# Optimization experiments

Hardware: AMD Instinct MI355X
Metric: run time of the kernel (lower is better)

The kernel has to match this reference:

```python
"""Hybrid streaming-encoder trunk: DEPTH layers, each a single adaLN-conditioned,
pre-RMSNormed mixer sub-layer. Two parallel token-mixer branches (short gated
causal convolution, differential attention with QK-norm + rotary under a
block-causal chunk mask) read the same normalised input. Each branch has a
Mamba-style SiLU gate path and is projected to D_MODEL. The branches are merged
by per-channel sigmoid gates computed from the input, followed by one output
projection and an adaLN-gated residual add.

Inputs:  x (BATCH, SEQ, D_MODEL) float32, c (BATCH, D_MODEL) float32,
         per-layer parameters stacked on a leading DEPTH axis.
Output:  (BATCH, SEQ, D_MODEL)
"""
import math
import jax, jax.numpy as jnp
from jax import lax

D_MODEL = 2048
BATCH = 1
SEQ = 8192
DEPTH = 4

CHUNK = 64
Q_BLOCK = 128
D_CONV = 1024
CONV_WIDTH = 3
N_HEADS = 8
HEAD_DIM = 64
V_DIM = 2 * HEAD_DIM
D_ATTN = N_HEADS * V_DIM
ROPE_THETA = 10000.0
EPS = 1e-6
LAMBDA_STD = 0.1
D_IN = 4 * D_CONV + 4 * D_ATTN + 2 * D_MODEL


def rms_norm(x, g):
    xf = x.astype(jnp.float32)
    y = xf * lax.rsqrt(jnp.mean(xf * xf, axis=-1, keepdims=True) + EPS)
    return (y * g.astype(jnp.float32)).astype(x.dtype)


def split_columns(p, sizes):
    outs, start = [], 0
    for s in sizes:
        outs.append(p[..., start:start + s])
        start += s
    return outs


def rope(x, pos):
    half = HEAD_DIM // 2
    inv = ROPE_THETA ** (-jnp.arange(half, dtype=jnp.float32) / half)
    ang = pos.astype(jnp.float32)[:, None] * inv[None, :]
    cos = jnp.cos(ang)[None, :, None, None, :]
    sin = jnp.sin(ang)[None, :, None, None, :]
    xf = x.astype(jnp.float32)
    x1, x2 = xf[..., :half], xf[..., half:]
    out = jnp.concatenate([x1 * cos - x2 * sin, x2 * cos + x1 * sin], axis=-1)
    return out.astype(x.dtype)


def short_conv_branch(u, b_gate, c_gate, z, conv_w, w_out):
    v = c_gate * u
    y = lax.conv_general_dilated(
        v, conv_w[:, None, :], window_strides=(1,),
        padding=((CONV_WIDTH - 1, 0),),
        dimension_numbers=("NWC", "WIO", "NWC"),
        feature_group_count=D_CONV)
    return (b_gate * y * jax.nn.silu(z)) @ w_out


def diff_attention(q, k, v, lam, lambda_init, subln_g):
    bsz, seq = q.shape[0], q.shape[1]
    scale = HEAD_DIM ** -0.5
    k_chunk = jnp.arange(seq) // CHUNK

    def block(i):
        start = i * Q_BLOCK
        qb = lax.dynamic_slice_in_dim(q, start, Q_BLOCK, axis=1)
        s = jnp.einsum("bqhcd,bkhcd->bhcqk", qb, k,
                       preferred_element_type=jnp.float32) * scale
        q_chunk = (start + jnp.arange(Q_BLOCK)) // CHUNK
        mask = k_chunk[None, :] <= q_chunk[:, None]
        s = jnp.where(mask, s, -jnp.inf)
        p = jax.nn.softmax(s, axis=-1)
        a = p[:, :, 0] - lam * p[:, :, 1]
        return jnp.einsum("bhqk,bkhe->bqhe", a.astype(v.dtype), v)

    out = lax.map(block, jnp.arange(seq // Q_BLOCK))
    out = jnp.moveaxis(out, 0, 1).reshape(bsz, seq, N_HEADS, V_DIM)
    out = rms_norm(out, subln_g) * (1.0 - lambda_init)
    return out.reshape(bsz, seq, D_ATTN)


def setup_inputs(seed: int = 0) -> dict:
    key = jax.random.key(seed)
    ks = jax.random.split(key, 18)
    f32 = jnp.float32
    n = lambda k, shape, s: jax.random.normal(k, shape, f32) * s
    return {
        "x": n(ks[0], (BATCH, SEQ, D_MODEL), 1.0),
        "c": n(ks[1], (BATCH, D_MODEL), 1.0),
        "ada_w": n(ks[2], (DEPTH, D_MODEL, 3 * D_MODEL), D_MODEL ** -0.5),
        "ada_b": n(ks[3], (DEPTH, 3 * D_MODEL), 0.01),
        "norm_g": 1.0 + n(ks[4], (DEPTH, D_MODEL), 0.01),
        "w_in": n(ks[5], (DEPTH, D_MODEL, D_IN), D_MODEL ** -0.5),
        "conv_w": n(ks[6], (DEPTH, CONV_WIDTH, D_CONV), CONV_WIDTH ** -0.5),
        "w_conv_out": n(ks[7], (DEPTH, D_CONV, D_MODEL), D_CONV ** -0.5),
        "q_norm_g": 1.0 + n(ks[8], (DEPTH, HEAD_DIM), 0.01),
        "k_norm_g": 1.0 + n(ks[9], (DEPTH, HEAD_DIM), 0.01),
        "lam_q1": n(ks[10], (DEPTH, HEAD_DIM), LAMBDA_STD),
        "lam_k1": n(ks[11], (DEPTH, HEAD_DIM), LAMBDA_STD),
        "lam_q2": n(ks[12], (DEPTH, HEAD_DIM), LAMBDA_STD),
        "lam_k2": n(ks[13], (DEPTH, HEAD_DIM), LAMBDA_STD),
        "subln_g": 1.0 + n(ks[14], (DEPTH, V_DIM), 0.01),
        "w_attn_out": n(ks[15], (DEPTH, D_ATTN, D_MODEL), D_ATTN ** -0.5),
        "w_o": n(ks[16], (DEPTH, D_MODEL, D_MODEL), D_MODEL ** -0.5),
    }


def reference(x, c, ada_w, ada_b, norm_g, w_in, conv_w, w_conv_out, q_norm_g, k_norm_g,
              lam_q1, lam_k1, lam_q2, lam_k2, subln_g, w_attn_out, w_o):
    bsz, seq = x.shape[0], x.shape[1]
    pos = jnp.arange(seq)
    c_act = jax.nn.silu(c)
    sizes = [D_CONV] * 4 + [D_ATTN] * 4 + [D_MODEL] * 2
    for l in range(DEPTH):
        mod = c_act @ ada_w[l] + ada_b[l]
        shift, scale, gate = jnp.split(mod, 3, axis=-1)
        h = rms_norm(x, norm_g[l]) * (1.0 + scale[:, None, :]) + shift[:, None, :]

        proj = h @ w_in[l]
        u, bg, cg, za, q, k, v, zb, ga, gb = split_columns(proj, sizes)

        y_conv = short_conv_branch(u, bg, cg, za, conv_w[l], w_conv_out[l])

        q = rope(rms_norm(q.reshape(bsz, seq, N_HEADS, 2, HEAD_DIM), q_norm_g[l]), pos)
        k = rope(rms_norm(k.reshape(bsz, seq, N_HEADS, 2, HEAD_DIM), k_norm_g[l]), pos)
        v = v.reshape(bsz, seq, N_HEADS, V_DIM)
        lambda_init = 0.8 - 0.6 * math.exp(-0.3 * l)
        lam = (jnp.exp(jnp.sum(lam_q1[l].astype(jnp.float32) * lam_k1[l].astype(jnp.float32)))
               - jnp.exp(jnp.sum(lam_q2[l].astype(jnp.float32) * lam_k2[l].astype(jnp.float32)))
               + lambda_init)
        o_attn = diff_attention(q, k, v, lam, lambda_init, subln_g[l])
        y_attn = (o_attn * jax.nn.silu(zb)) @ w_attn_out[l]

        merged = jax.nn.sigmoid(ga) * y_conv + jax.nn.sigmoid(gb) * y_attn
        x = x + gate[:, None, :] * (merged @ w_o[l])
    return x
```

## Files before the change

kernel.hip:

```cpp
#include <hip/hip_runtime.h>
#include <hip/hip_cooperative_groups.h>
#include <cstdio>
#include <cstdint>
namespace cg = cooperative_groups;
#ifndef REP_PRO
#define REP_PRO 1
#endif
#ifndef REP_NORM
#define REP_NORM 1
#endif
#ifndef REP_INPROJ
#define REP_INPROJ 1
#endif
#ifndef REP_ATT
#define REP_ATT 1
#endif
#ifndef REP_MERGE
#define REP_MERGE 1
#endif
#ifndef MK_MULTI
#define MK_MULTI 0
#endif
namespace pg8 {
#define PG8_LAS __attribute__((address_space(3)))
// ... 4 lines not shown
constexpr int BM = 256, BK = 64, HALF = 128, HTB = HALF * BK * 2  , STAGE_BYTES = 8 * HTB, NXCD = 8, WGM = 8;

__host__ __device__ __forceinline__ int lds_byte(int r, int c) { const int st = (r >> 4) * 2 + (c >> 5), rr = r & 15, cc = c & 31, ob = rr * 64 + cc * 2; return st * 1024 + (ob ^ (((ob >> 9) & 1) << 5)); }
__host__ __device__ __forceinline__ void stage_rc(int b, int& R, int& C) { const int st = b / 1024, sb = b % 1024, swz = sb ^ (((sb >> 9) & 1) << 5); R = (st >> 1) * 16 + swz / 64; C = (st & 1) * 32 + (swz % 64) / 2; }
__host__ __device__ __forceinline__ int perm32(int rho) { const int n = rho >> 4, i = rho & 15; return 8 * (i >> 2) + 4 * n + (i & 3); }

struct Unit { int pm, pn; };
struct Gemm { const bf16_t* A; const bf16_t* Bt; int M, N, K; };

struct StaticOrder {
    int nM, nN, nwg, G, c;
    __host__ __device__ void init(int M, int N, int G_, int c_) { nM = M / BM; nN = N / BM; nwg = nM * nN; G = G_; c = c_; }
    __host__ __device__ bool next(int i, Unit& u) const {
        const long L = (long)i * G + c; if (L >= nwg) return false;
        int wgid = (int)L; { const int q = nwg / NXCD, r = nwg % NXCD, xcd = wgid % NXCD, off = wgid / NXCD; wgid = (xcd < r ? xcd * (q + 1) : r * (q + 1) + (xcd - r) * q) + off; }
        const int nig = WGM * nN, gid = wgid / nig, fm = gid * WGM, gsz = (nM - fm) < WGM ? (nM - fm) : WGM;
        u.pm = fm + ((wgid % nig) % gsz); u.pn = (wgid % nig) / gsz; return true;
    }
    __device__ __forceinline__ void a_ready(const Unit&) const {}
    __device__ __forceinline__ void done(const Unit&) const {}
};

__device__ __forceinline__ unsigned cvt_pk_bf16(float lo, float hi) { unsigned r; asm volatile("v_cvt_pk_bf16_f32 %0, %1, %2" : "=v"(r) : "v"(lo), "v"(hi)); return r; }
__device__ __forceinline__ float bf_lo(unsigned w) { return __uint_as_float(w << 16); }
__device__ __forceinline__ float bf_hi(unsigned w) { return __uint_as_float(w & 0xffff0000u); }
__device__ __forceinline__ float fexp2(float x) { return __builtin_amdgcn_exp2f(x); }
__device__ __forceinline__ float frcp(float x) { return __builtin_amdgcn_rcpf(x); }
constexpr float L2E = 1.4426950408889634f;
__device__ __forceinline__ float silu_f(float x) { return x * frcp(1.0f + fexp2(-x * L2E)); }
__device__ __forceinline__ u32x4 pack8(const f32x4 a, const f32x4 b) { u32x4 w; w.x = cvt_pk_bf16(a[0], a[1]); w.y = cvt_pk_bf16(a[2], a[3]); w.z = cvt_pk_bf16(b[0], b[1]); w.w = cvt_pk_bf16(b[2], b[3]); return w; }

struct InProjEpi {
    static constexpr bool PERM = true, AFTER_DRAIN = false;
    bf16_t *Q, *Kb, *V, *VG, *GG, *ZB, *R, *SB; const float* qg; const float* kg; const float* rope; float qscale;
    __device__ __forceinline__ void operator()(const f32x4 (&acc)[2][2][4][2], const Unit& u, int wr, int wc, int fr, int fq) const {
        const int pn = u.pn; const int row0 = u.pm * BM + wr * 64 + fr;
        if (pn < 16) {
            const bool bz = pn >= 8; const int jt = pn & 7; bf16_t* out = bz ? GG : VG; const int col = jt * 128 + wc * 32 + 8 * fq;
#pragma unroll
            for (int ai = 0; ai < 2; ++ai)
#pragma unroll
                for (int m = 0; m < 4; ++m) { const int row = row0 + ai * HALF + m * 16;
                    f32x4 a0 = acc[ai][0][m][0], a1 = acc[ai][0][m][1], b0 = acc[ai][1][m][0], b1 = acc[ai][1][m][1];
                    if (bz) {
#pragma unroll
                        for (int j = 0; j < 4; ++j) { b0[j] = silu_f(b0[j]); b1[j] = silu_f(b1[j]); } }
                    *(u32x4*)(out + (size_t)row * 1024 + col) = pack8(a0 * b0, a1 * b1); }
        } else if (pn < 24) {
            const bool isk = pn >= 20; const int jt = (pn - 16) & 3; const float* gw = isk ? kg : qg; bf16_t* out = isk ? Kb : Q;
            const int d0 = 8 * fq; const int colbase = 64 * (4 * jt + wc) + d0; const float sc = isk ? 1.0f : qscale;
            const f32x4 gl0 = *(const f32x4*)(gw + d0), gl1 = *(const f32x4*)(gw + d0 + 4), gh0 = *(const f32x4*)(gw + 32 + d0), gh1 = *(const f32x4*)(gw + 32 + d0 + 4);
#pragma unroll
            for (int ai = 0; ai < 2; ++ai)
#pragma unroll
                for (int m = 0; m < 4; ++m) { const int row = row0 + ai * HALF + m * 16;
                    const f32x4 xl0 = acc[ai][0][m][0], xl1 = acc[ai][0][m][1], xh0 = acc[ai][1][m][0], xh1 = acc[ai][1][m][1];
                    float ss = 0.f;
#pragma unroll
                    for (int j = 0; j < 4; ++j) ss += xl0[j] * xl0[j] + xl1[j] * xl1[j] + xh0[j] * xh0[j] + xh1[j] * xh1[j];
                    ss += __shfl_xor(ss, 16); ss += __shfl_xor(ss, 32);
                    const float rn = __builtin_amdgcn_rsqf(ss * (1.0f / 64.0f) + 1e-6f);
                    const f32x4* rp = (const f32x4*)(rope + ((size_t)row * 32 + d0) * 2);
                    const f32x4 c0 = rp[0], c1 = rp[1], c2 = rp[2], c3 = rp[3];
                    const f32x4 al0 = xl0 * rn * gl0, al1 = xl1 * rn * gl1, ah0 = xh0 * rn * gh0, ah1 = xh1 * rn * gh1;
                    f32x4 ol0, ol1, oh0, oh1;
                    ol0[0] = al0[0] * c0[0] - ah0[0] * c0[1]; oh0[0] = ah0[0] * c0[0] + al0[0] * c0[1];
                    ol0[1] = al0[1] * c0[2] - ah0[1] * c0[3]; oh0[1] = ah0[1] * c0[2] + al0[1] * c0[3];
                    ol0[2] = al0[2] * c1[0] - ah0[2] * c1[1]; oh0[2] = ah0[2] * c1[0] + al0[2] * c1[1];
                    ol0[3] = al0[3] * c1[2] - ah0[3] * c1[3]; oh0[3] = ah0[3] * c1[2] + al0[3] * c1[3];
                    ol1[0] = al1[0] * c2[0] - ah1[0] * c2[1]; oh1[0] = ah1[0] * c2[0] + al1[0] * c2[1];
                    ol1[1] = al1[1] * c2[2] - ah1[1] * c2[3]; oh1[1] = ah1[1] * c2[2] + al1[1] * c2[3];
                    ol1[2] = al1[2] * c3[0] - ah1[2] * c3[1]; oh1[2] = ah1[2] * c3[0] + al1[2] * c3[1];
                    ol1[3] = al1[3] * c3[2] - ah1[3] * c3[3]; oh1[3] = ah1[3] * c3[2] + al1[3] * c3[3];
                    *(u32x4*)(out + (size_t)row * 1024 + colbase) = pack8(ol0 * sc, ol1 * sc);
                    *(u32x4*)(out + (size_t)row * 1024 + colbase + 32) = pack8(oh0 * sc, oh1 * sc); }
        } else if (pn < 32) {
            const bool zb = pn >= 28; const int jt = (pn - 24) & 3; bf16_t* out = zb ? ZB : V; const int col = jt * 256 + wc * 32 + 8 * fq;
#pragma unroll
            for (int ai = 0; ai < 2; ++ai)
#pragma unroll
                for (int m = 0; m < 4; ++m) { const int row = row0 + ai * HALF + m * 16;
#pragma unroll
                    for (int bj = 0; bj < 2; ++bj) { f32x4 a0 = acc[ai][bj][m][0], a1 = acc[ai][bj][m][1];
// ... 53 lines not shown
};
struct ResEpi {
    static constexpr bool PERM = false, AFTER_DRAIN = false;
    const float* xin; float* xout; const float* gate;
    __device__ __forceinline__ void operator()(const f32x4 (&acc)[2][2][4][2], const Unit& u, int wr, int wc, int fr, int fq) const {
        const int row0 = u.pm * BM + wr * 64 + fr, col0 = u.pn * BM + wc * 32 + 4 * fq;
        f32x4 gv[2][2];
#pragma unroll
        for (int bj = 0; bj < 2; ++bj)
#pragma unroll
            for (int n = 0; n < 2; ++n) gv[bj][n] = *(const f32x4*)(gate + col0 + bj * HALF + n * 16);
#pragma unroll
        for (int ai = 0; ai < 2; ++ai)
#pragma unroll
            for (int m = 0; m < 4; ++m) { const size_t off = (size_t)(row0 + ai * HALF + m * 16) * 2048 + col0;
#pragma unroll
                for (int bj = 0; bj < 2; ++bj)
#pragma unroll
                    for (int n = 0; n < 2; ++n) { const f32x4 xi = *(const f32x4*)(xin + off + bj * HALF + n * 16);
                        *(f32x4*)(xout + off + bj * HALF + n * 16) = xi + gv[bj][n] * acc[ai][bj][m][n]; } }
    }
};
template <class Epi, class Sched, bool ALIGN_EPI = false, bool SP2 = false>
__device__ __forceinline__ void gemm_phase(PG8_LAS unsigned char* lds, const Gemm g, const Sched& S, const Epi& E) {
    int tid_ = threadIdx.x; asm volatile("" : "+v"(tid_));
    const int tid = tid_, wid = __builtin_amdgcn_readfirstlane(tid >> 6), lane = tid & 63, wr = wid >> 2, wc = wid & 3, fr = lane & 15, fq = lane >> 4;
    const int K = g.K, nt = K / BK;
    unsigned voffA[2], voffB[2];
#pragma unroll
    for (int i = 0; i < 2; ++i) { int R, C; stage_rc(tid * 16 + i * 8192, R, C); const int Rb = Epi::PERM ? ((R & ~31) + perm32(R & 31)) : R;
        voffA[i] = (unsigned)(R * K + C) * 2u; voffB[i] = (unsigned)(Rb * K + C) * 2u; }
    const size_t kstep = (size_t)(BK * 2);
    const size_t hstep = (size_t)HALF * K * 2;
    const size_t tstep = 2 * hstep;
    const unsigned ldsw = (unsigned)wid * 1024u;
    const int aoff = lds_byte(wr * 64 + fr, fq * 8), boff = lds_byte(wc * 32 + fr, fq * 8);
#define PG8_SA(b, h) (((b) * 2 + (h)) * HTB)
#define PG8_SB(b, h) ((4 + (b) * 2 + (h)) * HTB)
#define PG8_STAGE(bufoff, gbase, voff) do { _Pragma("unroll") for (int _i = 0; _i < 2; ++_i) \
        __builtin_amdgcn_global_load_lds((const unsigned*)((const char*)(gbase) + (voff)[_i]), (PG8_LAS unsigned*)(lds + (bufoff) + ldsw + _i * 8192), 16, 0, 0); } while (0)
#define PG8_LDA(dst, b, h) do { _Pragma("unroll") for (int m = 0; m < 4; ++m) _Pragma("unroll") for (int k = 0; k < 2; ++k) dst[m][k] = *(const PG8_LAS bf16x8*)(lds + PG8_SA(b, h) + aoff + m * 2048 + k * 1024); } while (0)
#define PG8_LDB(dst, b, h) do { _Pragma("unroll") for (int n = 0; n < 2; ++n) _Pragma("unroll") for (int k = 0; k < 2; ++k) dst[n][k] = *(const PG8_LAS bf16x8*)(lds + PG8_SB(b, h) + boff + n * 2048 + k * 1024); } while (0)
#define PG8_MMA(ai, bj, At, Bt) do { __builtin_amdgcn_s_setprio(1); _Pragma("unroll") for (int m = 0; m < 4; ++m) _Pragma("unroll") for (int n = 0; n < 2; ++n) _Pragma("unroll") for (int k = 0; k < 2; ++k) \
        acc[ai][bj][m][n] = __builtin_amdgcn_mfma_f32_16x16x32_bf16(Bt[n][k], At[m][k], acc[ai][bj][m][n], 0, 0, 0); __builtin_amdgcn_s_setprio(0); } while (0)
#define PG8_WAIT_V(n) asm volatile("s_waitcnt vmcnt(" #n ")" ::: "memory")
#define PG8_WAIT_L(n) asm volatile("s_waitcnt lgkmcnt(" #n ")" ::: "memory")
#define PG8_BAR __builtin_amdgcn_s_barrier()
#define PG8_SCHED __builtin_amdgcn_sched_barrier(0)
// ... 90 lines not shown
#undef PG8_BAR
#undef PG8_SCHED
}
}
constexpr int S_ = 8192, D_ = 2048, DIN = 12288, DEPTH = 4;
constexpr size_t MiB = 1u << 20;
constexpr size_t WS_CTL = 3 * MiB, CTL_BYTES = 65536;
constexpr size_t WS_MOD = 0, WS_ROPE = 1 * MiB, WS_WIN = 4 * MiB, WS_WOUT = 196 * MiB, WS_WO = 228 * MiB, WS_H = 260 * MiB, WS_Q = 292 * MiB, WS_K = 308 * MiB, WS_V = 324 * MiB,
                 WS_VG = 340 * MiB, WS_GG = 356 * MiB, WS_ZB = 372 * MiB, WS_R = 388 * MiB, WS_SB = 420 * MiB, WS_YCAT = 452 * MiB, WS_MG = 484 * MiB, WS_X = 516 * MiB, WS_T = 580 * MiB, WS_END = 644 * MiB;
constexpr int LDS_BYTES = 147456;
#define LAS __attribute__((address_space(3)))
typedef unsigned short bf16;
typedef unsigned v4u __attribute__((ext_vector_type(4)));
typedef unsigned v2u __attribute__((ext_vector_type(2)));
typedef float f32x4 __attribute__((ext_vector_type(4)));
typedef float f32x16 __attribute__((ext_vector_type(16)));
typedef short bf16x8 __attribute__((ext_vector_type(8)));
typedef short s16x4 __attribute__((ext_vector_type(4)));
using pg8::cvt_pk_bf16; using pg8::bf_lo; using pg8::bf_hi; using pg8::fexp2; using pg8::frcp; using pg8::L2E;

struct Args { const float* in[17]; float* out; unsigned char* ws; int ph_lo, ph_hi; };

__device__ __forceinline__ float wave_sum(float v) {
#pragma unroll
    for (int o = 1; o < 64; o <<= 1) v += __shfl_xor(v, o);
    return v;
}
__device__ __forceinline__ int map_in(int n0) {
    if (n0 < 4096) { const int seg = n0 >> 10, ch = n0 & 1023; const int tile = ((seg & 1) ? 8 : 0) + (ch >> 7); return tile * 256 + ((seg >> 1) ? 128 : 0) + (ch & 127); }
    if (n0 < 6144) { const int isk = n0 >= 5120, e = n0 - (isk ? 5120 : 4096), g = e >> 6, d = e & 63; return (16 + 4 * isk + (g >> 2)) * 256 + 128 * (d >> 5) + 32 * (g & 3) + (d & 31); }
    if (n0 < 8192) return n0;
    { const int isb = n0 >= 10240, j = n0 - (isb ? 10240 : 8192); return (32 + (j >> 7)) * 256 + 128 * isb + (j & 127); }
}
__device__ __forceinline__ void transpose_item(const float* W, int N, bf16* WT, int ldd, int koff, int k0, int n0, int drow0, LAS float* scr, int lane) {
    {
        f32x4 v[8]; const float* src = W + (size_t)(k0 + (lane >> 3)) * N + n0 + 4 * (lane & 7);
#pragma unroll
        for (int i = 0; i < 8; ++i) v[i] = __builtin_nontemporal_load((const f32x4*)(src + (size_t)(8 * i) * N));
#pragma unroll
        for (int i = 0; i < 8; ++i) { LAS float* d = scr + (8 * i + (lane >> 3)) * 33 + 4 * (lane & 7); d[0] = v[i].x; d[1] = v[i].y; d[2] = v[i].z; d[3] = v[i].w; }
    }
    asm volatile("s_waitcnt lgkmcnt(0)" ::: "memory");
    const int c = lane & 7;
#pragma unroll
    for (int j = 0; j < 4; ++j) { const int n = (lane >> 3) + 8 * j; const LAS float* s = scr + (8 * c) * 33 + n;
        v4u o; o.x = cvt_pk_bf16(s[0 * 33], s[1 * 33]); o.y = cvt_pk_bf16(s[2 * 33], s[3 * 33]); o.z = cvt_pk_bf16(s[4 * 33], s[5 * 33]); o.w = cvt_pk_bf16(s[6 * 33], s[7 * 33]);
        *(v4u*)(WT + (size_t)(drow0 + n) * ldd + koff + k0 + 8 * c) = o; }
    asm volatile("s_waitcnt lgkmcnt(0)" ::: "memory");
}
// ... 60 lines not shown
        for (int j = 0; j < 8; ++j) { w0[j] = cw[ch + j]; w1[j] = cw[1024 + ch + j]; w2[j] = cw[2048 + ch + j]; v0[j] = 0.f; v1[j] = 0.f; }
        if (t0 > 0) { const v4u a = *(const v4u*)(VG + (size_t)(t0 - 2) * 1024 + ch), b = *(const v4u*)(VG + (size_t)(t0 - 1) * 1024 + ch);
            v0[0] = bf_lo(a.x); v0[1] = bf_hi(a.x); v0[2] = bf_lo(a.y); v0[3] = bf_hi(a.y); v0[4] = bf_lo(a.z); v0[5] = bf_hi(a.z); v0[6] = bf_lo(a.w); v0[7] = bf_hi(a.w);
            v1[0] = bf_lo(b.x); v1[1] = bf_hi(b.x); v1[2] = bf_lo(b.y); v1[3] = bf_hi(b.y); v1[4] = bf_lo(b.z); v1[5] = bf_hi(b.z); v1[6] = bf_lo(b.w); v1[7] = bf_hi(b.w); }
#pragma unroll
        for (int i = 0; i < 8; ++i) { const v4u a = *(const v4u*)(VG + (size_t)(t0 + i) * 1024 + ch), gq = *(const v4u*)(GG + (size_t)(t0 + i) * 1024 + ch);
            float v2[8], gv[8], y[8];
            v2[0] = bf_lo(a.x); v2[1] = bf_hi(a.x); v2[2] = bf_lo(a.y); v2[3] = bf_hi(a.y); v2[4] = bf_lo(a.z); v2[5] = bf_hi(a.z); v2[6] = bf_lo(a.w); v2[7] = bf_hi(a.w);
            gv[0] = bf_lo(gq.x); gv[1] = bf_hi(gq.x); gv[2] = bf_lo(gq.y); gv[3] = bf_hi(gq.y); gv[4] = bf_lo(gq.z); gv[5] = bf_hi(gq.z); gv[6] = bf_lo(gq.w); gv[7] = bf_hi(gq.w);
#pragma unroll
            for (int j = 0; j < 8; ++j) { y[j] = gv[j] * (w0[j] * v0[j] + w1[j] * v1[j] + w2[j] * v2[j]); v0[j] = v1[j]; v1[j] = v2[j]; }
            v4u o; o.x = cvt_pk_bf16(y[0], y[1]); o.y = cvt_pk_bf16(y[2], y[3]); o.z = cvt_pk_bf16(y[4], y[5]); o.w = cvt_pk_bf16(y[6], y[7]);
            *(v4u*)(YCAT + (size_t)(t0 + i) * 1024 + ch) = o; }
    }
}
namespace att {
constexpr int KS = 144, VS = 320, KT_BYTES = 2 * 64 * KS, VT_BYTES = 64 * VS, BUF = KT_BYTES + VT_BYTES;
constexpr float THR = 24.0f;
__device__ __forceinline__ int crow(int r, int hi) { return (r & 3) + 8 * (r >> 2) + 4 * hi; }
__device__ __forceinline__ s16x4 vtr(const LAS unsigned char* p) { return __builtin_bit_cast(s16x4, __builtin_amdgcn_ds_read_tr16_b64_v4i16((LAS s16x4*)p)); }
#define ATT_SB() __builtin_amdgcn_sched_barrier(0)
__device__ __forceinline__ bf16x8 pack_slab(const f32x16& p, int s2) { v4u u_; u_.x = cvt_pk_bf16(p[8 * s2], p[8 * s2 + 1]); u_.y = cvt_pk_bf16(p[8 * s2 + 2], p[8 * s2 + 3]); u_.z = cvt_pk_bf16(p[8 * s2 + 4], p[8 * s2 + 5]); u_.w = cvt_pk_bf16(p[8 * s2 + 6], p[8 * s2 + 7]); return __builtin_bit_cast(bf16x8, u_); }
__device__ __forceinline__ void unit(LAS unsigned char* lds, const bf16* Q, const bf16* K, const bf16* V, const bf16* ZB, bf16* YCAT, const float* subg, float lam, float oscale, int h, int qb, int tid_in, int lane_in, int w) {
    int tid = tid_in; asm volatile("" : "+v"(tid)); int lane = tid & 63;
    const int c = w >> 2, wq = w & 3; int r32 = lane & 31, hi = lane >> 5;
    const int q0 = 128 * qb + 32 * wq, NT = 2 * qb + 2, ntw = (q0 >> 6) + 1;
    bf16x8 qf[4];
    { const bf16* qp = Q + (size_t)(q0 + r32) * 1024 + 128 * h + 64 * c + 8 * hi;
#pragma unroll
      for (int ks = 0; ks < 4; ++ks) qf[ks] = *(const bf16x8*)(qp + 16 * ks); }
    const int key_s = tid >> 4, ch_s = tid & 15;
    const unsigned goff = (unsigned)(key_s * 1024 + ch_s * 8) * 2u;
    const char* kgb = (const char*)(K + 128 * h); const char* vgb = (const char*)(V + 128 * h);
    const int kdst = (ch_s >> 3) * 64 * KS + key_s * KS + (ch_s & 7) * 16, vdst = 2 * KT_BYTES + key_s * VS + ch_s * 16;
    v4u kr[2], vr[2];
#define ATT_LOADK(t) do { _Pragma("unroll") for (int i_ = 0; i_ < 2; ++i_) kr[i_] = *(const v4u*)(kgb + (size_t)(64 * (t) + 32 * i_) * 2048 + goff); } while (0)
#define ATT_LOADV(t) do { _Pragma("unroll") for (int i_ = 0; i_ < 2; ++i_) vr[i_] = *(const v4u*)(vgb + (size_t)(64 * (t) + 32 * i_) * 2048 + goff); } while (0)
#define ATT_STOREK(b) do { _Pragma("unroll") for (int i_ = 0; i_ < 2; ++i_) *(LAS v4u*)(lds + (b) * KT_BYTES + kdst + 32 * i_ * KS) = kr[i_]; } while (0)
#define ATT_STOREV(b) do { _Pragma("unroll") for (int i_ = 0; i_ < 2; ++i_) *(LAS v4u*)(lds + (b) * VT_BYTES + vdst + 32 * i_ * VS) = vr[i_]; } while (0)
    const int kfo = c * 64 * KS + r32 * KS + hi * 16;
    const int vfo = 2 * KT_BYTES + (4 * hi + ((lane & 15) >> 2)) * VS + (16 * ((lane >> 4) & 1) + 4 * (lane & 3)) * 2;
    ATT_LOADK(0); ATT_LOADV(0); ATT_STOREK(0); ATT_STOREV(0); ATT_LOADK(1); ATT_STOREK(1);
    f32x16 o[4];
#pragma unroll
    for (int b = 0; b < 4; ++b) o[b] = f32x16{};
    float mref = 0.f, l = 0.f; bool zero = true;
    f32x16 sa = f32x16{}, sb = f32x16{}, sc = f32x16{}, sd = f32x16{};
    __syncthreads();
    { const LAS unsigned char* kb = lds + kfo;
#pragma unroll
      for (int ks = 0; ks < 4; ++ks) { const bf16x8 a0 = *(const LAS bf16x8*)(kb + ks * 32), a1 = *(const LAS bf16x8*)(kb + 32 * KS + ks * 32);
          sa = __builtin_amdgcn_mfma_f32_32x32x16_bf16(a0, qf[ks], sa, 0, 0, 0); sb = __builtin_amdgcn_mfma_f32_32x32x16_bf16(a1, qf[ks], sb, 0, 0, 0); }
      float rm = fmaxf(sa[0], sb[0]);
#pragma unroll
      for (int r_ = 1; r_ < 16; ++r_) rm = fmaxf(rm, fmaxf(sa[r_], sb[r_]));
      rm = fmaxf(rm, __shfl_xor(rm, 32));
      if (__any(fabsf(rm) > THR)) { mref = rm; zero = false; } }
#define ATT_EXP8(P, s2) do { if (zero) { _Pragma("unroll") for (int r_ = 0; r_ < 8; ++r_) { P[8 * (s2) + r_] = fexp2(P[8 * (s2) + r_]); ls += P[8 * (s2) + r_]; } } \
        else { _Pragma("unroll") for (int r_ = 0; r_ < 8; ++r_) { P[8 * (s2) + r_] = fexp2(P[8 * (s2) + r_] - mref); ls += P[8 * (s2) + r_]; } } } while (0)
#define ATT_VRD(dst, s_) do { _Pragma("unroll") for (int b_ = 0; b_ < 4; ++b_) { const s16x4 lo_ = vtr(vb + (s_) * 16 * VS + b_ * 64), hh_ = vtr(vb + (s_) * 16 * VS + 8 * VS + b_ * 64); \
        dst[b_] = (bf16x8){lo_[0], lo_[1], lo_[2], lo_[3], hh_[0], hh_[1], hh_[2], hh_[3]}; } } while (0)
#define ATT_PV(vf, pw_) do { _Pragma("unroll") for (int b_ = 0; b_ < 4; ++b_) o[b_] = __builtin_amdgcn_mfma_f32_32x32x16_bf16(vf[b_], pw_, o[b_], 0, 0, 0); } while (0)
#define ATT_STEP(C0, C1, N0, N1, t) do { \
        __syncthreads(); \
        if ((t) + 2 < NT) ATT_LOADK((t) + 2); \
        if ((t) + 1 < NT) ATT_LOADV((t) + 1); \
        const LAS unsigned char* kb = lds + (((t) + 1) & 1) * KT_BYTES + kfo; const LAS unsigned char* vb = lds + ((t) & 1) * VT_BYTES + vfo; \
        { float rm = fmaxf(C0[0], C1[0]); \
          _Pragma("unroll") for (int r_ = 1; r_ < 16; ++r_) rm = fmaxf(rm, fmaxf(C0[r_], C1[r_])); \
          rm = fmaxf(rm, __shfl_xor(rm, 32)); \
          if (__any(rm > mref + THR)) { const float mn = fmaxf(mref, rm); const float al = fexp2(mref - mn); mref = mn; l *= al; zero = false; \
              _Pragma("unroll") for (int b_ = 0; b_ < 4; ++b_) o[b_] *= al; } } \
        bf16x8 kf[4], vfa[4]; float ls = 0.f; bf16x8 pwa; \
        _Pragma("unroll") for (int ks = 0; ks < 2; ++ks) { kf[2 * ks] = *(const LAS bf16x8*)(kb + ks * 32); kf[2 * ks + 1] = *(const LAS bf16x8*)(kb + 32 * KS + ks * 32); } \
        ATT_VRD(vfa, 0); ATT_SB(); ATT_EXP8(C0, 0); pwa = pack_slab(C0, 0); ATT_SB(); \
        N0 = __builtin_amdgcn_mfma_f32_32x32x16_bf16(kf[0], qf[0], f32x16{}, 0, 0, 0); N1 = __builtin_amdgcn_mfma_f32_32x32x16_bf16(kf[1], qf[0], f32x16{}, 0, 0, 0); \
        N0 = __builtin_amdgcn_mfma_f32_32x32x16_bf16(kf[2], qf[1], N0, 0, 0, 0); N1 = __builtin_amdgcn_mfma_f32_32x32x16_bf16(kf[3], qf[1], N1, 0, 0, 0); \
        _Pragma("unroll") for (int ks = 0; ks < 2; ++ks) { kf[2 * ks] = *(const LAS bf16x8*)(kb + (ks + 2) * 32); kf[2 * ks + 1] = *(const LAS bf16x8*)(kb + 32 * KS + (ks + 2) * 32); } \
        ATT_PV(vfa, pwa); ATT_VRD(vfa, 1); ATT_EXP8(C0, 1); pwa = pack_slab(C0, 1); ATT_SB(); \
        N0 = __builtin_amdgcn_mfma_f32_32x32x16_bf16(kf[0], qf[2], N0, 0, 0, 0); N1 = __builtin_amdgcn_mfma_f32_32x32x16_bf16(kf[1], qf[2], N1, 0, 0, 0); \
        N0 = __builtin_amdgcn_mfma_f32_32x32x16_bf16(kf[2], qf[3], N0, 0, 0, 0); N1 = __builtin_amdgcn_mfma_f32_32x32x16_bf16(kf[3], qf[3], N1, 0, 0, 0); \
        ATT_PV(vfa, pwa); ATT_VRD(vfa, 2); ATT_EXP8(C1, 0); pwa = pack_slab(C1, 0); ATT_SB(); \
        ATT_PV(vfa, pwa); ATT_VRD(vfa, 3); ATT_EXP8(C1, 1); pwa = pack_slab(C1, 1); ATT_SB(); \
        ATT_PV(vfa, pwa); l += ls; \
        if ((t) + 1 >= ntw) { asm volatile("" ::: "memory"); _Pragma("unroll") for (int r_ = 0; r_ < 16; ++r_) { N0[r_] = -1e30f; N1[r_] = -1e30f; } } \
        if ((t) + 2 < NT) ATT_STOREK((t) & 1); \
        if ((t) + 1 < NT) ATT_STOREV(((t) + 1) & 1); \
    } while (0)
    for (int t = 0; t < NT; t += 2) { ATT_STEP(sa, sb, sc, sd, t); ATT_STEP(sc, sd, sa, sb, t + 1); }
#undef ATT_LOADK
#undef ATT_LOADV
#undef ATT_STOREK
#undef ATT_STOREV
#undef ATT_EXP8
#undef ATT_VRD
#undef ATT_PV
#undef ATT_STEP
    __syncthreads();
    l += __shfl_xor(l, 32); const float inv = 1.0f / l;
    { int t2 = tid_in; asm volatile("" : "+v"(t2)); lane = t2 & 63; r32 = lane & 31; hi = lane >> 5; }
    LAS float* ex = (LAS float*)lds + wq * 4096;
    if (c == 1) {
#pragma unroll
        for (int b = 0; b < 4; ++b)
#pragma unroll
            for (int r = 0; r < 16; ++r) ex[(32 * b + crow(r, hi)) * 32 + r32] = o[b][r] * inv;
    }
    __syncthreads();
    if (c == 0) {
        float ss = 0.f;
#pragma unroll
        for (int b = 0; b < 4; ++b)
#pragma unroll
            for (int r = 0; r < 16; ++r) { const float v = o[b][r] * inv - lam * ex[(32 * b + crow(r, hi)) * 32 + r32]; o[b][r] = v; ss += v * v; }
        ss += __shfl_xor(ss, 32);
        const float rn = __builtin_amdgcn_rsqf(ss * (1.0f / 128.0f) + 1e-6f) * oscale;
        const int row = q0 + r32;
#pragma unroll
        for (int b = 0; b < 4; ++b)
#pragma unroll
            for (int g = 0; g < 4; ++g) { const int dv = 32 * b + 8 * g + 4 * hi;
                const v2u z = *(const v2u*)(ZB + (size_t)row * 1024 + 128 * h + dv); const f32x4 sg = *(const f32x4*)(subg + dv);
                v2u wv; wv.x = cvt_pk_bf16(o[b][4 * g] * rn * sg.x * bf_lo(z.x), o[b][4 * g + 1] * rn * sg.y * bf_hi(z.x)); wv.y = cvt_pk_bf16(o[b][4 * g + 2] * rn * sg.z * bf_lo(z.y), o[b][4 * g + 3] * rn * sg.w * bf_hi(z.y));
                *(v2u*)(YCAT + (size_t)S_ * 1024 + (size_t)row * 1024 + 128 * h + dv) = wv; }
    }
    __syncthreads();
}
}

#define XB_TMO      128
#define XB_XCNT(j)  (256  + 64 * (j))
#define XB_XSUB(j)  (1280 + 64 * (j))
#define XB_XGEN(j)  (2304 + 64 * (j))
#define XB_TOP      3328
#define XB_TOPGEN   3392
#define XCD_BAR_WORDS 3456
#define XB_SPIN_CAP (1u << 18)

// ... 40 lines not shown
        if (old + 1u == (gen + 1u) * nloc) {
            __builtin_amdgcn_fence(__ATOMIC_RELEASE, "agent");
            asm volatile("s_waitcnt vmcnt(0)" ::: "memory");
            const unsigned og = xb_add(&bar[XB_TOP], 1u);
            const unsigned tg = og / nx;
            if (og + 1u == (tg + 1u) * nx) xb_add(&bar[XB_TOPGEN], 1u);
            else XB_SPIN(xb_ld(&bar[XB_TOPGEN]) == tg, bar);
            __builtin_amdgcn_fence(__ATOMIC_ACQUIRE, "agent");
            xb_add(&bar[XB_XGEN(b.x)], 1u);
            asm volatile("s_waitcnt vmcnt(0)" ::: "memory");
        } else {
            XB_SPIN(xb_ld(&bar[XB_XGEN(b.x)]) == gen, bar);
            __builtin_amdgcn_fence(__ATOMIC_ACQUIRE, "agent");
            asm volatile("s_waitcnt vmcnt(0)" ::: "memory");
        }
    }
    __syncthreads();
}

__global__ void __launch_bounds__(512, 2) mega_fwd(Args args) {
    extern __shared__ __attribute__((aligned(16))) unsigned char lds_raw[];
    LAS unsigned char* lds = (LAS unsigned char*)lds_raw;
    int tid = threadIdx.x, lane = tid & 63, wave = __builtin_amdgcn_readfirstlane(tid >> 6);
#define RELAUNDER() do { tid = threadIdx.x; asm volatile("" : "+v"(tid)); lane = tid & 63; wave = __builtin_amdgcn_readfirstlane(tid >> 6); } while (0)
    unsigned char* ws = args.ws;
    const int lo = args.ph_lo, hi = args.ph_hi;
    volatile LAS unsigned* bst = (volatile LAS unsigned*)(lds + 131072 + 32);
    if (tid < 2) bst[tid] = 0u;
    __syncthreads();
    XcdBarrier bar = xcd_barrier_post((unsigned*)(ws + WS_CTL), bst);
#define IN(k) (lo <= (k) && (k) < hi)
#define SEAM(k) do { if (IN(k) && IN((k) + 1)) { if ((k) == 0) cg::this_grid().sync(); else xcd_barrier(bar); } } while (0)
    if (IN(0)) {
#ifndef NO_PRO
 for (int rep_ = 0; rep_ < REP_PRO; ++rep_) { prologue(args, lds, tid, lane, wave); __syncthreads(); }
#endif
 }
    SEAM(0);
    bf16* Hb = (bf16*)(ws + WS_H); bf16* Qb = (bf16*)(ws + WS_Q); bf16* Kb = (bf16*)(ws + WS_K); bf16* Vb = (bf16*)(ws + WS_V); bf16* VG = (bf16*)(ws + WS_VG); bf16* GG = (bf16*)(ws + WS_GG);
    bf16* ZB = (bf16*)(ws + WS_ZB); bf16* Rb = (bf16*)(ws + WS_R); bf16* SBb = (bf16*)(ws + WS_SB); bf16* YC = (bf16*)(ws + WS_YCAT); bf16* MG = (bf16*)(ws + WS_MG); float* XW = (float*)(ws + WS_X);
    for (int l = 0; l < DEPTH; ++l) {
        const int pb = 1 + 5 * l;
        const float* mod = (const float*)(ws + WS_MOD) + l * 6144;
        const float* xin = (l == 0) ? args.in[0] : XW; float* xout = (l == DEPTH - 1) ? args.out : XW;
#ifndef NO_NORM
        RELAUNDER();
        if (IN(pb)) for (int rep_ = 0; rep_ < REP_NORM; ++rep_) norm_phase(xin, args.in[4] + l * D_, mod, Hb, lane, wave);
#endif
        SEAM(pb);
        if (IN(pb + 1)) {
            pg8::Gemm g{Hb, (const bf16*)(ws + WS_WIN) + (size_t)l * DIN * D_, S_, DIN, D_}; pg8::StaticOrder S; S.init(S_, DIN, gridDim.x, (int)blockIdx.x);
            pg8::InProjEpi E{Qb, Kb, Vb, VG, GG, ZB, Rb, SBb, args.in[8] + l * 64, args.in[9] + l * 64, (const float*)(ws + WS_ROPE), 0.125f * L2E};
#ifndef NO_INPROJ
            for (int rep_ = 0; rep_ < REP_INPROJ; ++rep_) pg8::gemm_phase<pg8::InProjEpi, pg8::StaticOrder, true, true>(lds, g, S, E);
#endif
        }
        SEAM(pb + 1);
        if (IN(pb + 2)) { RELAUNDER();
#ifndef NO_CONV
            conv_phase(VG, GG, args.in[6] + l * 3 * 1024, YC, tid);
#endif
            const float s1 = wave_sum(args.in[10][l * 64 + lane] * args.in[11][l * 64 + lane]), s2 = wave_sum(args.in[12][l * 64 + lane] * args.in[13][l * 64 + lane]);
            const float linit = 0.8f - 0.6f * expf(-0.3f * (float)l); const float lam = expf(s1) - expf(s2) + linit;
#ifndef NO_ATT
            for (int rep_ = 0; rep_ < REP_ATT; ++rep_)
            for (int pr = blockIdx.x; pr < 256; pr += gridDim.x) { const int h = pr & 7, pi = pr >> 3;
                att::unit(lds, Qb, Kb, Vb, ZB, YC, args.in[14] + l * 128, lam, 1.0f - linit, h, 63 - pi, tid, lane, wave);
                att::unit(lds, Qb, Kb, Vb, ZB, YC, args.in[14] + l * 128, lam, 1.0f - linit, h, pi, tid, lane, wave); }
#endif
        }
        SEAM(pb + 2);
        if (IN(pb + 3)) {
            pg8::StaticOrder S; S.init(S_, D_, gridDim.x, (int)blockIdx.x); bf16* Tb = (bf16*)(ws + WS_T);
#ifndef NO_MERGE
            for (int rep_ = 0; rep_ < REP_MERGE; ++rep_) {
            { pg8::Gemm g{YC, (const bf16*)(ws + WS_WOUT) + (size_t)l * D_ * D_, S_, D_, 1024}; pg8::Merge1Epi E{Rb, Tb};
              pg8::gemm_phase<pg8::Merge1Epi, pg8::StaticOrder, true, true>(lds, g, S, E); }
            { pg8::Gemm g{YC + (size_t)S_ * 1024, (const bf16*)(ws + WS_WOUT) + (size_t)l * D_ * D_ + (size_t)D_ * 1024, S_, D_, 1024}; pg8::Merge2Epi E{SBb, Tb, MG};
              pg8::gemm_phase<pg8::Merge2Epi, pg8::StaticOrder, true, true>(lds, g, S, E); }
            }
#endif
        }
        SEAM(pb + 3);
        if (IN(pb + 4)) {
            pg8::Gemm g{MG, (const bf16*)(ws + WS_WO) + (size_t)l * D_ * D_, S_, D_, D_}; pg8::StaticOrder S; S.init(S_, D_, gridDim.x, (int)blockIdx.x);
            pg8::ResEpi E{xin, xout, mod + 4096};
#ifndef NO_RES
            pg8::gemm_phase<pg8::ResEpi, pg8::StaticOrder, true, true>(lds, g, S, E);
#endif
        }
        SEAM(pb + 4);
    }
#undef IN
#undef SEAM
}
constexpr int N_PHASES = 1 + 5 * DEPTH;

extern "C" void kernel_launch(void* const* d_in, const int* in_sizes, int n_in, void* d_out, int out_size, void* d_ws, size_t ws_size, hipStream_t stream) {
    static int grid = 0;
    if (grid == 0) {
        if (n_in != 17 || out_size != S_ * D_ || ws_size < WS_END) { fprintf(stderr, "kernel_launch: unexpected shapes (n_in %d out %d ws %zu)\n", n_in, out_size, ws_size); grid = -1; return; }
        int dev = 0, cus = 0, per_cu = 0;
        hipGetDevice(&dev); hipDeviceGetAttribute(&cus, hipDeviceAttributeMultiprocessorCount, dev);
        if (hipFuncSetAttribute((const void*)mega_fwd, hipFuncAttributeMaxDynamicSharedMemorySize, LDS_BYTES) != hipSuccess) { fprintf(stderr, "kernel_launch: hipFuncSetAttribute failed\n"); grid = -1; return; }
        if (hipOccupancyMaxActiveBlocksPerMultiprocessor(&per_cu, (const void*)mega_fwd, 512, LDS_BYTES) != hipSuccess || per_cu < 1) { fprintf(stderr, "kernel_launch: occupancy query says %d\n", per_cu); per_cu = 1; }
        (void)hipGetLastError();
        grid = cus * 1;
        if (grid > 256) grid = 256;
    }
    if (grid < 0) return;
    if (hipMemsetAsync((char*)d_ws + WS_CTL, 0, CTL_BYTES, stream) != hipSuccess) { fprintf(stderr, "kernel_launch: memset failed\n"); return; }
// ... 13 lines not shown
```

Measured before the change: 3.678 ms.

## Cut attention VGPR pressure: Q fragments in LDS, max folded into MFMA

The attention unit now keeps its Q fragments in per-wave LDS instead of registers and reloads them each step. It folds the running-max subtraction into the MFMA accumulator init (negm), so the exp loop no longer needs a branch or a per-element subtract. Row max uses v_max3, and the max is reduced across half-waves with permlane32_swap only when a rescale is needed. Wave reductions use ds_swizzle and permlane32_swap instead of shfl_xor, lane ids are rebuilt from mbcnt, and the K/V global prefetch moves after the QK MFMAs. This trades extra LDS reads and an occupied LDS region for lower register pressure and cheaper softmax math, but it shifts online-softmax numerics and depends on LDS space beyond the K/V tiles being free.

```diff
diff --git a/kernel.hip b/kernel.hip
--- a/kernel.hip
+++ b/kernel.hip
@@ -50,6 +50,9 @@
 };
 
 __device__ __forceinline__ unsigned cvt_pk_bf16(float lo, float hi) { unsigned r; asm volatile("v_cvt_pk_bf16_f32 %0, %1, %2" : "=v"(r) : "v"(lo), "v"(hi)); return r; }
+template <int MASK> __device__ __forceinline__ float swz_xor(float v) { static_assert(MASK > 0 && MASK < 32, "ds_swizzle bit mode"); return __int_as_float(__builtin_amdgcn_ds_swizzle(__float_as_int(v), (MASK << 10) | 0x1f)); }
+__device__ __forceinline__ float sum_x32(float v) { auto r = __builtin_amdgcn_permlane32_swap(__float_as_uint(v), __float_as_uint(v), false, false); return __uint_as_float(r[0]) + __uint_as_float(r[1]); }
+__device__ __forceinline__ float max_x32(float v) { auto r = __builtin_amdgcn_permlane32_swap(__float_as_uint(v), __float_as_uint(v), false, false); return fmaxf(__uint_as_float(r[0]), __uint_as_float(r[1])); }
 __device__ __forceinline__ float bf_lo(unsigned w) { return __uint_as_float(w << 16); }
 __device__ __forceinline__ float bf_hi(unsigned w) { return __uint_as_float(w & 0xffff0000u); }
 __device__ __forceinline__ float fexp2(float x) { return __builtin_amdgcn_exp2f(x); }
@@ -86,7 +89,7 @@
                     float ss = 0.f;
 #pragma unroll
                     for (int j = 0; j < 4; ++j) ss += xl0[j] * xl0[j] + xl1[j] * xl1[j] + xh0[j] * xh0[j] + xh1[j] * xh1[j];
-                    ss += __shfl_xor(ss, 16); ss += __shfl_xor(ss, 32);
+                    ss += swz_xor<16>(ss); ss = sum_x32(ss);
                     const float rn = __builtin_amdgcn_rsqf(ss * (1.0f / 64.0f) + 1e-6f);
                     const f32x4* rp = (const f32x4*)(rope + ((size_t)row * 32 + d0) * 2);
                     const f32x4 c0 = rp[0], c1 = rp[1], c2 = rp[2], c3 = rp[3];
@@ -186,8 +189,8 @@
     }
 };
 template <class Epi, class Sched, bool ALIGN_EPI = false, bool SP2 = false>
-__device__ __forceinline__ void gemm_phase(PG8_LAS unsigned char* lds, const Gemm g, const Sched& S, const Epi& E) {
-    int tid_ = threadIdx.x; asm volatile("" : "+v"(tid_));
+__device__ __forceinline__ void gemm_phase(PG8_LAS unsigned char* lds, const Gemm g, const Sched& S, const Epi& E, int wave_sgpr) {
+    int tid_ = wave_sgpr * 64 + (int)__builtin_amdgcn_mbcnt_hi(~0u, __builtin_amdgcn_mbcnt_lo(~0u, 0u)); asm volatile("" : "+v"(tid_));
     const int tid = tid_, wid = __builtin_amdgcn_readfirstlane(tid >> 6), lane = tid & 63, wr = wid >> 2, wc = wid & 3, fr = lane & 15, fq = lane >> 4;
     const int K = g.K, nt = K / BK;
     unsigned voffA[2], voffB[2];
@@ -324,9 +327,8 @@
 struct Args { const float* in[17]; float* out; unsigned char* ws; int ph_lo, ph_hi; };
 
 __device__ __forceinline__ float wave_sum(float v) {
-#pragma unroll
-    for (int o = 1; o < 64; o <<= 1) v += __shfl_xor(v, o);
-    return v;
+    v += pg8::swz_xor<1>(v); v += pg8::swz_xor<2>(v); v += pg8::swz_xor<4>(v); v += pg8::swz_xor<8>(v); v += pg8::swz_xor<16>(v);
+    return pg8::sum_x32(v);
 }
 __device__ __forceinline__ int map_in(int n0) {
     if (n0 < 4096) { const int seg = n0 >> 10, ch = n0 & 1023; const int tile = ((seg & 1) ? 8 : 0) + (ch >> 7); return tile * 256 + ((seg >> 1) ? 128 : 0) + (ch & 127); }
@@ -433,13 +435,14 @@
 #define ATT_SB() __builtin_amdgcn_sched_barrier(0)
 __device__ __forceinline__ bf16x8 pack_slab(const f32x16& p, int s2) { v4u u_; u_.x = cvt_pk_bf16(p[8 * s2], p[8 * s2 + 1]); u_.y = cvt_pk_bf16(p[8 * s2 + 2], p[8 * s2 + 3]); u_.z = cvt_pk_bf16(p[8 * s2 + 4], p[8 * s2 + 5]); u_.w = cvt_pk_bf16(p[8 * s2 + 6], p[8 * s2 + 7]); return __builtin_bit_cast(bf16x8, u_); }
 __device__ __forceinline__ void unit(LAS unsigned char* lds, const bf16* Q, const bf16* K, const bf16* V, const bf16* ZB, bf16* YCAT, const float* subg, float lam, float oscale, int h, int qb, int tid_in, int lane_in, int w) {
-    int tid = tid_in; asm volatile("" : "+v"(tid)); int lane = tid & 63;
+    int lane = (int)__builtin_amdgcn_mbcnt_hi(~0u, __builtin_amdgcn_mbcnt_lo(~0u, 0u)); asm volatile("" : "+v"(lane)); const int tid = w * 64 + lane;
     const int c = w >> 2, wq = w & 3; int r32 = lane & 31, hi = lane >> 5;
     const int q0 = 128 * qb + 32 * wq, NT = 2 * qb + 2, ntw = (q0 >> 6) + 1;
-    bf16x8 qf[4];
+    LAS unsigned char* qlds = lds + 2 * KT_BYTES + 2 * VT_BYTES + w * 4096 + lane * 16;
     { const bf16* qp = Q + (size_t)(q0 + r32) * 1024 + 128 * h + 64 * c + 8 * hi;
 #pragma unroll
-      for (int ks = 0; ks < 4; ++ks) qf[ks] = *(const bf16x8*)(qp + 16 * ks); }
+      for (int ks = 0; ks < 4; ++ks) *(LAS bf16x8*)(qlds + ks * 1024) = *(const bf16x8*)(qp + 16 * ks); }
+#define ATT_Q(ks) (*(const LAS bf16x8*)(qlds + (ks) * 1024))
     const int key_s = tid >> 4, ch_s = tid & 15;
     const unsigned goff = (unsigned)(key_s * 1024 + ch_s * 8) * 2u;
     const char* kgb = (const char*)(K + 128 * h); const char* vgb = (const char*)(V + 128 * h);
@@ -455,42 +458,48 @@
     f32x16 o[4];
 #pragma unroll
     for (int b = 0; b < 4; ++b) o[b] = f32x16{};
-    float mref = 0.f, l = 0.f; bool zero = true;
+    float mref = 0.f, l = 0.f; f32x16 negm = f32x16{}; asm volatile("" : "+v"(negm));
     f32x16 sa = f32x16{}, sb = f32x16{}, sc = f32x16{}, sd = f32x16{};
     __syncthreads();
     { const LAS unsigned char* kb = lds + kfo;
 #pragma unroll
       for (int ks = 0; ks < 4; ++ks) { const bf16x8 a0 = *(const LAS bf16x8*)(kb + ks * 32), a1 = *(const LAS bf16x8*)(kb + 32 * KS + ks * 32);
-          sa = __builtin_amdgcn_mfma_f32_32x32x16_bf16(a0, qf[ks], sa, 0, 0, 0); sb = __builtin_amdgcn_mfma_f32_32x32x16_bf16(a1, qf[ks], sb, 0, 0, 0); }
+          sa = __builtin_amdgcn_mfma_f32_32x32x16_bf16(a0, ATT_Q(ks), sa, 0, 0, 0); sb = __builtin_amdgcn_mfma_f32_32x32x16_bf16(a1, ATT_Q(ks), sb, 0, 0, 0); }
       float rm = fmaxf(sa[0], sb[0]);
 #pragma unroll
       for (int r_ = 1; r_ < 16; ++r_) rm = fmaxf(rm, fmaxf(sa[r_], sb[r_]));
-      rm = fmaxf(rm, __shfl_xor(rm, 32));
-      if (__any(fabsf(rm) > THR)) { mref = rm; zero = false; } }
-#define ATT_EXP8(P, s2) do { if (zero) { _Pragma("unroll") for (int r_ = 0; r_ < 8; ++r_) { P[8 * (s2) + r_] = fexp2(P[8 * (s2) + r_]); ls += P[8 * (s2) + r_]; } } \
-        else { _Pragma("unroll") for (int r_ = 0; r_ < 8; ++r_) { P[8 * (s2) + r_] = fexp2(P[8 * (s2) + r_] - mref); ls += P[8 * (s2) + r_]; } } } while (0)
+      rm = pg8::max_x32(rm);
+      if (__any(rm < -THR)) { mref = fminf(rm, 0.f);
+#pragma unroll
+          for (int r_ = 0; r_ < 16; ++r_) { sa[r_] -= mref; sb[r_] -= mref; negm[r_] = -mref; } } }
+#define ATT_EXP8(P, s2) do { _Pragma("unroll") for (int r_ = 0; r_ < 8; ++r_) { P[8 * (s2) + r_] = fexp2(P[8 * (s2) + r_]); ls += P[8 * (s2) + r_]; } } while (0)
 #define ATT_VRD(dst, s_) do { _Pragma("unroll") for (int b_ = 0; b_ < 4; ++b_) { const s16x4 lo_ = vtr(vb + (s_) * 16 * VS + b_ * 64), hh_ = vtr(vb + (s_) * 16 * VS + 8 * VS + b_ * 64); \
         dst[b_] = (bf16x8){lo_[0], lo_[1], lo_[2], lo_[3], hh_[0], hh_[1], hh_[2], hh_[3]}; } } while (0)
 #define ATT_PV(vf, pw_) do { _Pragma("unroll") for (int b_ = 0; b_ < 4; ++b_) o[b_] = __builtin_amdgcn_mfma_f32_32x32x16_bf16(vf[b_], pw_, o[b_], 0, 0, 0); } while (0)
+#define ATT_MAX3(a_, b_, c_) ({ float r__; asm("v_max3_f32 %0, %1, %2, %3" : "=v"(r__) : "v"(a_), "v"(b_), "v"(c_)); r__; })
+#define ATT_ROWMAX(dst, X0, X1) do { float a__ = ATT_MAX3(X0[0], X0[1], X1[0]), b__ = ATT_MAX3(X0[2], X0[3], X1[1]); a__ = ATT_MAX3(a__, X1[2], X1[3]); \
+        _Pragma("unroll") for (int r_ = 4; r_ < 16; r_ += 4) { a__ = ATT_MAX3(a__, X0[r_], X0[r_ + 1]); b__ = ATT_MAX3(b__, X0[r_ + 2], X0[r_ + 3]); a__ = ATT_MAX3(a__, X1[r_], X1[r_ + 1]); b__ = ATT_MAX3(b__, X1[r_ + 2], X1[r_ + 3]); } \
+        dst = ATT_MAX3(a__, b__, b__); } while (0)
 #define ATT_STEP(C0, C1, N0, N1, t) do { \
         __syncthreads(); \
-        if ((t) + 2 < NT) ATT_LOADK((t) + 2); \
-        if ((t) + 1 < NT) ATT_LOADV((t) + 1); \
         const LAS unsigned char* kb = lds + (((t) + 1) & 1) * KT_BYTES + kfo; const LAS unsigned char* vb = lds + ((t) & 1) * VT_BYTES + vfo; \
-        { float rm = fmaxf(C0[0], C1[0]); \
-          _Pragma("unroll") for (int r_ = 1; r_ < 16; ++r_) rm = fmaxf(rm, fmaxf(C0[r_], C1[r_])); \
-          rm = fmaxf(rm, __shfl_xor(rm, 32)); \
-          if (__any(rm > mref + THR)) { const float mn = fmaxf(mref, rm); const float al = fexp2(mref - mn); mref = mn; l *= al; zero = false; \
+        { float rm; ATT_ROWMAX(rm, C0, C1); \
+          if (__any(rm > THR)) { rm = pg8::max_x32(rm); const float dl = fmaxf(rm, 0.f); mref += dl; const float al = fexp2(-dl); l *= al; \
+              _Pragma("unroll") for (int r_ = 0; r_ < 16; ++r_) { C0[r_] -= dl; C1[r_] -= dl; negm[r_] = -mref; } \
               _Pragma("unroll") for (int b_ = 0; b_ < 4; ++b_) o[b_] *= al; } } \
-        bf16x8 kf[4], vfa[4]; float ls = 0.f; bf16x8 pwa; \
+        bf16x8 kf[4], vfa[4], qa, qb_; float ls = 0.f; bf16x8 pwa; \
+        qa = ATT_Q(0); qb_ = ATT_Q(1); \
         _Pragma("unroll") for (int ks = 0; ks < 2; ++ks) { kf[2 * ks] = *(const LAS bf16x8*)(kb + ks * 32); kf[2 * ks + 1] = *(const LAS bf16x8*)(kb + 32 * KS + ks * 32); } \
         ATT_VRD(vfa, 0); ATT_SB(); ATT_EXP8(C0, 0); pwa = pack_slab(C0, 0); ATT_SB(); \
-        N0 = __builtin_amdgcn_mfma_f32_32x32x16_bf16(kf[0], qf[0], f32x16{}, 0, 0, 0); N1 = __builtin_amdgcn_mfma_f32_32x32x16_bf16(kf[1], qf[0], f32x16{}, 0, 0, 0); \
-        N0 = __builtin_amdgcn_mfma_f32_32x32x16_bf16(kf[2], qf[1], N0, 0, 0, 0); N1 = __builtin_amdgcn_mfma_f32_32x32x16_bf16(kf[3], qf[1], N1, 0, 0, 0); \
+        N0 = __builtin_amdgcn_mfma_f32_32x32x16_bf16(kf[0], qa, negm, 0, 0, 0); N1 = __builtin_amdgcn_mfma_f32_32x32x16_bf16(kf[1], qa, negm, 0, 0, 0); \
+        N0 = __builtin_amdgcn_mfma_f32_32x32x16_bf16(kf[2], qb_, N0, 0, 0, 0); N1 = __builtin_amdgcn_mfma_f32_32x32x16_bf16(kf[3], qb_, N1, 0, 0, 0); \
+        qa = ATT_Q(2); qb_ = ATT_Q(3); \
         _Pragma("unroll") for (int ks = 0; ks < 2; ++ks) { kf[2 * ks] = *(const LAS bf16x8*)(kb + (ks + 2) * 32); kf[2 * ks + 1] = *(const LAS bf16x8*)(kb + 32 * KS + (ks + 2) * 32); } \
         ATT_PV(vfa, pwa); ATT_VRD(vfa, 1); ATT_EXP8(C0, 1); pwa = pack_slab(C0, 1); ATT_SB(); \
-        N0 = __builtin_amdgcn_mfma_f32_32x32x16_bf16(kf[0], qf[2], N0, 0, 0, 0); N1 = __builtin_amdgcn_mfma_f32_32x32x16_bf16(kf[1], qf[2], N1, 0, 0, 0); \
-        N0 = __builtin_amdgcn_mfma_f32_32x32x16_bf16(kf[2], qf[3], N0, 0, 0, 0); N1 = __builtin_amdgcn_mfma_f32_32x32x16_bf16(kf[3], qf[3], N1, 0, 0, 0); \
+        N0 = __builtin_amdgcn_mfma_f32_32x32x16_bf16(kf[0], qa, N0, 0, 0, 0); N1 = __builtin_amdgcn_mfma_f32_32x32x16_bf16(kf[1], qa, N1, 0, 0, 0); \
+        N0 = __builtin_amdgcn_mfma_f32_32x32x16_bf16(kf[2], qb_, N0, 0, 0, 0); N1 = __builtin_amdgcn_mfma_f32_32x32x16_bf16(kf[3], qb_, N1, 0, 0, 0); \
+        ATT_SB(); if ((t) + 2 < NT) ATT_LOADK((t) + 2); \
+        if ((t) + 1 < NT) ATT_LOADV((t) + 1); \
         ATT_PV(vfa, pwa); ATT_VRD(vfa, 2); ATT_EXP8(C1, 0); pwa = pack_slab(C1, 0); ATT_SB(); \
         ATT_PV(vfa, pwa); ATT_VRD(vfa, 3); ATT_EXP8(C1, 1); pwa = pack_slab(C1, 1); ATT_SB(); \
         ATT_PV(vfa, pwa); l += ls; \
@@ -499,6 +508,8 @@
         if ((t) + 1 < NT) ATT_STOREV(((t) + 1) & 1); \
     } while (0)
     for (int t = 0; t < NT; t += 2) { ATT_STEP(sa, sb, sc, sd, t); ATT_STEP(sc, sd, sa, sb, t + 1); }
+#undef ATT_MAX3
+#undef ATT_ROWMAX
 #undef ATT_LOADK
 #undef ATT_LOADV
 #undef ATT_STOREK
@@ -508,8 +519,8 @@
 #undef ATT_PV
 #undef ATT_STEP
     __syncthreads();
-    l += __shfl_xor(l, 32); const float inv = 1.0f / l;
-    { int t2 = tid_in; asm volatile("" : "+v"(t2)); lane = t2 & 63; r32 = lane & 31; hi = lane >> 5; }
+    l = pg8::sum_x32(l); const float inv = 1.0f / l;
+    { lane = (int)__builtin_amdgcn_mbcnt_hi(~0u, __builtin_amdgcn_mbcnt_lo(~0u, 0u)); asm volatile("" : "+v"(lane)); r32 = lane & 31; hi = lane >> 5; }
     LAS float* ex = (LAS float*)lds + wq * 4096;
     if (c == 1) {
 #pragma unroll
@@ -524,7 +535,7 @@
         for (int b = 0; b < 4; ++b)
 #pragma unroll
             for (int r = 0; r < 16; ++r) { const float v = o[b][r] * inv - lam * ex[(32 * b + crow(r, hi)) * 32 + r32]; o[b][r] = v; ss += v * v; }
-        ss += __shfl_xor(ss, 32);
+        ss = pg8::sum_x32(ss);
         const float rn = __builtin_amdgcn_rsqf(ss * (1.0f / 128.0f) + 1e-6f) * oscale;
         const int row = q0 + r32;
 #pragma unroll
@@ -611,7 +622,7 @@
     extern __shared__ __attribute__((aligned(16))) unsigned char lds_raw[];
     LAS unsigned char* lds = (LAS unsigned char*)lds_raw;
     int tid = threadIdx.x, lane = tid & 63, wave = __builtin_amdgcn_readfirstlane(tid >> 6);
-#define RELAUNDER() do { tid = threadIdx.x; asm volatile("" : "+v"(tid)); lane = tid & 63; wave = __builtin_amdgcn_readfirstlane(tid >> 6); } while (0)
+#define RELAUNDER() do { lane = (int)__builtin_amdgcn_mbcnt_hi(~0u, __builtin_amdgcn_mbcnt_lo(~0u, 0u)); asm volatile("" : "+v"(lane)); tid = wave * 64 + lane; } while (0)
     unsigned char* ws = args.ws;
     const int lo = args.ph_lo, hi = args.ph_hi;
     volatile LAS unsigned* bst = (volatile LAS unsigned*)(lds + 131072 + 32);
@@ -641,7 +652,7 @@
             pg8::Gemm g{Hb, (const bf16*)(ws + WS_WIN) + (size_t)l * DIN * D_, S_, DIN, D_}; pg8::StaticOrder S; S.init(S_, DIN, gridDim.x, (int)blockIdx.x);
             pg8::InProjEpi E{Qb, Kb, Vb, VG, GG, ZB, Rb, SBb, args.in[8] + l * 64, args.in[9] + l * 64, (const float*)(ws + WS_ROPE), 0.125f * L2E};
 #ifndef NO_INPROJ
-            for (int rep_ = 0; rep_ < REP_INPROJ; ++rep_) pg8::gemm_phase<pg8::InProjEpi, pg8::StaticOrder, true, true>(lds, g, S, E);
+            for (int rep_ = 0; rep_ < REP_INPROJ; ++rep_) pg8::gemm_phase<pg8::InProjEpi, pg8::StaticOrder, true, true>(lds, g, S, E, wave);
 #endif
         }
         SEAM(pb + 1);
@@ -664,9 +675,9 @@
 #ifndef NO_MERGE
             for (int rep_ = 0; rep_ < REP_MERGE; ++rep_) {
             { pg8::Gemm g{YC, (const bf16*)(ws + WS_WOUT) + (size_t)l * D_ * D_, S_, D_, 1024}; pg8::Merge1Epi E{Rb, Tb};
-              pg8::gemm_phase<pg8::Merge1Epi, pg8::StaticOrder, true, true>(lds, g, S, E); }
+              pg8::gemm_phase<pg8::Merge1Epi, pg8::StaticOrder, true, true>(lds, g, S, E, wave); }
             { pg8::Gemm g{YC + (size_t)S_ * 1024, (const bf16*)(ws + WS_WOUT) + (size_t)l * D_ * D_ + (size_t)D_ * 1024, S_, D_, 1024}; pg8::Merge2Epi E{SBb, Tb, MG};
-              pg8::gemm_phase<pg8::Merge2Epi, pg8::StaticOrder, true, true>(lds, g, S, E); }
+              pg8::gemm_phase<pg8::Merge2Epi, pg8::StaticOrder, true, true>(lds, g, S, E, wave); }
             }
 #endif
         }
@@ -675,7 +686,7 @@
             pg8::Gemm g{MG, (const bf16*)(ws + WS_WO) + (size_t)l * D_ * D_, S_, D_, D_}; pg8::StaticOrder S; S.init(S_, D_, gridDim.x, (int)blockIdx.x);
             pg8::ResEpi E{xin, xout, mod + 4096};
 #ifndef NO_RES
-            pg8::gemm_phase<pg8::ResEpi, pg8::StaticOrder, true, true>(lds, g, S, E);
+            pg8::gemm_phase<pg8::ResEpi, pg8::StaticOrder, true, true>(lds, g, S, E, wave);
 #endif
         }
         SEAM(pb + 4);
```

Measured after the change: 3.486 ms. 5.2% less time.
